# Optimization experiments

Measured on AMD Instinct MI355X. Metric: run time of the kernel, lower is better.

The kernel has to match this reference:

```python
"""Hybrid decoder trunk: 2 layers of Hymba-style parallel head groups with an
mLSTM matrix-memory group (xLSTM) and a short gated convolution group (LFM2),
each followed by a dense SwiGLU FFN. 16 learned meta tokens are prepended
before layer 1 and dropped after the final RMSNorm.

Inputs : x (BATCH, SEQ, D_MODEL) float32 plus per-layer parameters (leading DEPTH axis).
Output : (BATCH, SEQ, D_MODEL)
"""
import jax, jax.numpy as jnp
from jax import lax
import numpy as np

D_MODEL = 2048
BATCH = 8
SEQ = 2048
DEPTH = 2

N_META = 16
MLSTM_W = D_MODEL // 2
CONV_W = D_MODEL - MLSTM_W
MLSTM_HEADS = 4
DV = MLSTM_W // MLSTM_HEADS
DQK = DV // 2
QK_W = MLSTM_HEADS * DQK
CHUNK = 64
CONV_K = 3
D_FF = -(-8 * D_MODEL // (3 * 256)) * 256
GATE_CAP = 15.0
EPS = 1e-6
SPLIT_SIZES = (QK_W, QK_W, MLSTM_W, MLSTM_W, MLSTM_HEADS, MLSTM_HEADS, CONV_W, CONV_W, CONV_W)
D_IN = sum(SPLIT_SIZES)


def rmsnorm(x, w):
    xf = x.astype(jnp.float32)
    y = xf * lax.rsqrt(jnp.mean(xf * xf, axis=-1, keepdims=True) + EPS)
    return (y * w.astype(jnp.float32)).astype(x.dtype)


def mlstm_chunkwise(q, k, v, log_i, log_f):
    """Stabilised chunkwise-parallel mLSTM.
    q, k: [B,H,T,DQK]; v: [B,H,T,DV]; log_i, log_f: [B,H,T]; T multiple of CHUNK.
    Returns h_tilde = (C_t q_t) / max(|n_t . q_t|, 1)  [B,H,T,DV]."""
    b_, h_, t_, _ = q.shape
    nc = t_ // CHUNK

    def to_chunks(a):
        return jnp.moveaxis(a.reshape(a.shape[:2] + (nc, CHUNK) + a.shape[3:]), 2, 0)

    causal = jnp.tril(jnp.ones((CHUNK, CHUNK), dtype=bool))

    def step(carry, inp):
        c_st, n_st, m_st = carry
        qb, kb, vb, li, lf = inp
        b = jnp.cumsum(lf, axis=-1)
        dmat = jnp.where(causal, b[..., :, None] - b[..., None, :] + li[..., None, :], -jnp.inf)
        inter = b + m_st[..., None]
        m_t = jnp.maximum(inter, jnp.max(dmat, axis=-1))
        w_inter = jnp.exp(inter - m_t)
        s_w = jnp.einsum('bhtd,bhsd->bhts', qb, kb) * jnp.exp(dmat - m_t[..., None])
        num = (w_inter[..., None] * jnp.einsum('bhtd,bhde->bhte', qb, c_st)
               + jnp.einsum('bhts,bhse->bhte', s_w, vb))
        den = w_inter * jnp.einsum('bhtd,bhd->bht', qb, n_st) + jnp.sum(s_w, axis=-1)
        h = num / jnp.maximum(jnp.abs(den), jnp.exp(-m_t))[..., None]
        b_end = b[..., -1]
        decay = b_end[..., None] - b + li
        m_new = jnp.maximum(b_end + m_st, jnp.max(decay, axis=-1))
        w_old = jnp.exp(b_end + m_st - m_new)
        w_in = jnp.exp(decay - m_new[..., None])
        c_new = w_old[..., None, None] * c_st + jnp.einsum('bhs,bhsd,bhse->bhde', w_in, kb, vb)
        n_new = w_old[..., None] * n_st + jnp.einsum('bhs,bhsd->bhd', w_in, kb)
        return (c_new, n_new, m_new), h

    init = (jnp.zeros((b_, h_, q.shape[-1], v.shape[-1]), jnp.float32),
            jnp.zeros((b_, h_, q.shape[-1]), jnp.float32),
            jnp.zeros((b_, h_), jnp.float32))
    _, hs = lax.scan(step, init, tuple(map(to_chunks, (q, k, v, log_i, log_f))))
    return jnp.moveaxis(hs, 0, 2).reshape(b_, h_, t_, v.shape[-1])


def mlstm_group(q, k, v, i_raw, f_raw):
    """q,k: [B,L,H,DQK]; v: [B,L,H,DV]; i_raw,f_raw: [B,L,H]. Meta tokens form a
    leading partial chunk: inert positions are prepended so real frames start on a
    chunk boundary."""
    seq_len = q.shape[1]
    pad_front = (-N_META) % CHUNK
    pad_back = (-(pad_front + seq_len)) % CHUNK
    tr = lambda a: jnp.moveaxis(a.astype(jnp.float32), 1, 2)
    q, k, v = tr(q) * (DQK ** -0.5), tr(k), tr(v)
    log_i = tr(GATE_CAP * jnp.tanh(i_raw.astype(jnp.float32) / GATE_CAP))
    log_f = jax.nn.log_sigmoid(tr(GATE_CAP * jnp.tanh(f_raw.astype(jnp.float32) / GATE_CAP)))
    pad4 = ((0, 0), (0, 0), (pad_front, pad_back), (0, 0))
    pad3 = ((0, 0), (0, 0), (pad_front, pad_back))
    q, k, v = jnp.pad(q, pad4), jnp.pad(k, pad4), jnp.pad(v, pad4)
    log_i = jnp.pad(log_i, pad3, constant_values=-jnp.inf)
    log_f = jnp.pad(log_f, pad3)
    h = mlstm_chunkwise(q, k, v, log_i, log_f)
    return h[:, :, pad_front:pad_front + seq_len]


def short_conv_group(u, gate_b, gate_c, conv_w):
    """y = B * causal_depthwise_conv3(C * u); u, gates: [B,L,CONV_W]; conv_w: [CONV_K, CONV_W]."""
    a = gate_c * u
    seq_len = a.shape[1]
    ap = jnp.pad(a, ((0, 0), (CONV_K - 1, 0), (0, 0)))
    conv = sum(ap[:, j:j + seq_len] * conv_w[j] for j in range(CONV_K))
    return gate_b * conv


def setup_inputs(seed: int = 0) -> dict:
    key = jax.random.key(seed)
    ks = jax.random.split(key, 14)
    nrm = lambda k, shape, s: jax.random.normal(k, shape, jnp.float32) * s
    gain = lambda k, shape: 1.0 + 0.02 * jax.random.normal(k, shape, jnp.float32)
    b_i = nrm(ks[4], (DEPTH, MLSTM_HEADS), 0.1)
    b_f = 3.0 + nrm(ks[5], (DEPTH, MLSTM_HEADS), 0.5)
    return {
        "x": nrm(ks[0], (BATCH, SEQ, D_MODEL), 1.0),
        "meta_tokens": nrm(ks[1], (N_META, D_MODEL), 1.0),
        "norm_mix_w": gain(ks[2], (DEPTH, D_MODEL)),
        "w_in": nrm(ks[3], (DEPTH, D_MODEL, D_IN), D_MODEL ** -0.5),
        "b_gates": jnp.concatenate([b_i, b_f], axis=-1),
        "conv_w": nrm(ks[6], (DEPTH, CONV_K, CONV_W), CONV_K ** -0.5),
        "mlstm_norm_w": gain(ks[7], (DEPTH, MLSTM_W)),
        "w_out": nrm(ks[8], (DEPTH, D_MODEL, D_MODEL), D_MODEL ** -0.5),
        "norm_ffn_w": gain(ks[9], (DEPTH, D_MODEL)),
        "w_gate": nrm(ks[10], (DEPTH, D_MODEL, D_FF), D_MODEL ** -0.5),
        "w_up": nrm(ks[11], (DEPTH, D_MODEL, D_FF), D_MODEL ** -0.5),
        "w_down": nrm(ks[12], (DEPTH, D_FF, D_MODEL), D_FF ** -0.5),
        "norm_final_w": gain(ks[13], (D_MODEL,)),
    }


def reference(x, meta_tokens, norm_mix_w, w_in, b_gates, conv_w, mlstm_norm_w, w_out,
              norm_ffn_w, w_gate, w_up, w_down, norm_final_w):
    bsz = x.shape[0]
    meta = jnp.broadcast_to(meta_tokens.astype(x.dtype)[None], (bsz, N_META, D_MODEL))
    h = jnp.concatenate([meta, x], axis=1)
    seq_len = h.shape[1]
    split_points = np.cumsum(SPLIT_SIZES)[:-1].tolist()
    for l in range(DEPTH):
        hn = rmsnorm(h, norm_mix_w[l])
        proj = hn @ w_in[l]
        q, k, v, og, ig, fg, u, gb, gc = jnp.split(proj, split_points, axis=-1)
        ig = ig + b_gates[l, :MLSTM_HEADS]
        fg = fg + b_gates[l, MLSTM_HEADS:]
        hm = mlstm_group(q.reshape(bsz, seq_len, MLSTM_HEADS, DQK),
                         k.reshape(bsz, seq_len, MLSTM_HEADS, DQK),
                         v.reshape(bsz, seq_len, MLSTM_HEADS, DV), ig, fg)
        hm = rmsnorm(hm, mlstm_norm_w[l].reshape(MLSTM_HEADS, 1, DV))
        hm = jnp.moveaxis(hm, 1, 2).reshape(bsz, seq_len, MLSTM_W).astype(h.dtype)
        hm = jax.nn.sigmoid(og) * hm
        hc = short_conv_group(u, gb, gc, conv_w[l])
        h = h + jnp.concatenate([hm, hc], axis=-1) @ w_out[l]
        hf = rmsnorm(h, norm_ffn_w[l])
        h = h + (jax.nn.silu(hf @ w_gate[l]) * (hf @ w_up[l])) @ w_down[l]
    out = rmsnorm(h, norm_final_w)
    return out[:, N_META:]
```

## Files before the change

### kernel.hip

```cpp
#include <hip/hip_runtime.h>
#include <hip/hip_cooperative_groups.h>
#include <cstdio>
#include <cstdint>
namespace cg = cooperative_groups;
namespace pg8 {
#define PG8_LAS __attribute__((address_space(3)))
typedef unsigned short bf16_t;
typedef short bf16x8 __attribute__((ext_vector_type(8)));
typedef float f32x4 __attribute__((ext_vector_type(4)));
typedef unsigned u32x4 __attribute__((ext_vector_type(4)));
constexpr int BM = 256, BK = 64, HALF = 128, HTB = HALF * BK * 2  , STAGE_BYTES = 8 * HTB, NXCD = 8, WGM = 8;

__host__ __device__ __forceinline__ int lds_byte(int r, int c) { const int st = (r >> 4) * 2 + (c >> 5), rr = r & 15, cc = c & 31, ob = rr * 64 + cc * 2; return st * 1024 + (ob ^ (((ob >> 9) & 1) << 5)); }
__host__ __device__ __forceinline__ void stage_rc(int b, int& R, int& C) { const int st = b / 1024, sb = b % 1024, swz = sb ^ (((sb >> 9) & 1) << 5); R = (st >> 1) * 16 + swz / 64; C = (st & 1) * 32 + (swz % 64) / 2; }
__host__ __device__ __forceinline__ int perm32(int rho) { const int n = rho >> 4, i = rho & 15; return 8 * (i >> 2) + 4 * n + (i & 3); }

struct Unit { int pm, pn; };
struct Gemm { const bf16_t* A; const bf16_t* Bt; int M, N, K; };

struct StaticOrder {
    int nM, nN, nwg, G, c;
    __host__ __device__ void init(int M, int N, int G_, int c_) { nM = M / BM; nN = N / BM; nwg = nM * nN; G = G_; c = c_; }
    __host__ __device__ bool next(int i, Unit& u) const {
        const long L = (long)i * G + c; if (L >= nwg) return false;
// ... 57 lines not shown
        if (wr == 1) PG8_BAR;
        PG8_WAIT_V(4); PG8_BAR;
        PG8_STAGE(PG8_SB(1, 0), cB + kstep, voffB); PG8_STAGE(PG8_SA(1, 0), cA + kstep, voffA); PG8_STAGE(PG8_SB(1, 1), cB + hstep + kstep, voffB);
        PG8_WAIT_V(6); PG8_BAR;
    }
    for (;;) {
        const bool has_next = S.next(ui + 1, nxt);
        const char* nA = has_next ? (const char*)g.A + (size_t)nxt.pm * tstep : cA; const char* nB = has_next ? (const char*)g.Bt + (size_t)nxt.pn * tstep : cB;
        for (int t = 0; t < nt; t += 2) {
            const bool last = (t == nt - 2);
            const char* a1 = cA + (size_t)(t + 1) * kstep;
            const char* a2 = last ? nA : cA + (size_t)(t + 2) * kstep; const char* b2 = last ? nB : cB + (size_t)(t + 2) * kstep;
            const char* a3 = a2 + kstep; const char* b3 = b2 + kstep;
            if (last && has_next) S.a_ready(nxt);
            if constexpr (SP2) {
            PG8_LDB(B0, 0, 0); PG8_LDB(B1, 0, 1); PG8_SCHED; PG8_LDA(At, 0, 0); PG8_STAGE(PG8_SA(1, 1), a1 + hstep, voffA);
            PG8_WAIT_V(8); PG8_WAIT_L(0); PG8_BAR; PG8_MMA(0, 0, At, B0); PG8_MMA(0, 1, At, B1); PG8_BAR; PG8_SCHED;
            PG8_LDA(At, 0, 1); PG8_STAGE(PG8_SB(0, 0), b2, voffB); PG8_STAGE(PG8_SB(0, 1), b2 + hstep, voffB); PG8_STAGE(PG8_SA(0, 0), a2, voffA);
            PG8_WAIT_V(8); PG8_WAIT_L(0); PG8_BAR; PG8_MMA(1, 0, At, B0); PG8_MMA(1, 1, At, B1); PG8_BAR; PG8_SCHED;
            PG8_LDB(B0, 1, 0); PG8_LDB(B1, 1, 1); PG8_SCHED; PG8_LDA(At, 1, 0); PG8_STAGE(PG8_SA(0, 1), a2 + hstep, voffA);
            PG8_WAIT_V(8); PG8_WAIT_L(0); PG8_BAR; PG8_MMA(0, 0, At, B0); PG8_MMA(0, 1, At, B1); PG8_BAR; PG8_SCHED;
            PG8_LDA(At, 1, 1); PG8_STAGE(PG8_SB(1, 0), b3, voffB); PG8_STAGE(PG8_SB(1, 1), b3 + hstep, voffB); PG8_STAGE(PG8_SA(1, 0), a3, voffA);
            PG8_WAIT_V(8); PG8_WAIT_L(0); PG8_BAR; PG8_MMA(1, 0, At, B0); PG8_MMA(1, 1, At, B1); PG8_BAR; PG8_SCHED;
            } else {
            PG8_LDB(B0, 0, 0); PG8_SCHED; PG8_LDA(At, 0, 0); PG8_STAGE(PG8_SA(1, 1), a1 + hstep, voffA);
            PG8_WAIT_L(8); PG8_BAR; PG8_WAIT_L(0); PG8_MMA(0, 0, At, B0); PG8_BAR; PG8_SCHED;
            PG8_LDB(B1, 0, 1); PG8_STAGE(PG8_SB(0, 0), b2, voffB);
            PG8_BAR; PG8_WAIT_L(0); PG8_MMA(0, 1, At, B1); PG8_BAR;
            PG8_LDA(At, 0, 1); PG8_STAGE(PG8_SA(0, 0), a2, voffA);
            PG8_BAR; PG8_WAIT_L(0); PG8_MMA(1, 0, At, B0); PG8_BAR; PG8_SCHED;
            PG8_STAGE(PG8_SB(0, 1), b2 + hstep, voffB);
            PG8_WAIT_V(6); PG8_BAR; PG8_MMA(1, 1, At, B1); PG8_BAR;
            PG8_LDB(B0, 1, 0); PG8_SCHED; PG8_LDA(At, 1, 0); PG8_STAGE(PG8_SA(0, 1), a2 + hstep, voffA);
            PG8_WAIT_L(8); PG8_BAR; PG8_WAIT_L(0); PG8_MMA(0, 0, At, B0); PG8_BAR; PG8_SCHED;
            PG8_LDB(B1, 1, 1); PG8_STAGE(PG8_SB(1, 0), b3, voffB);
            PG8_BAR; PG8_WAIT_L(0); PG8_MMA(0, 1, At, B1); PG8_BAR;
            PG8_LDA(At, 1, 1); PG8_STAGE(PG8_SA(1, 0), a3, voffA);
            PG8_BAR; PG8_WAIT_L(0); PG8_MMA(1, 0, At, B0); PG8_BAR; PG8_SCHED;
            PG8_STAGE(PG8_SB(1, 1), b3 + hstep, voffB);
            PG8_WAIT_V(6); PG8_BAR; PG8_MMA(1, 1, At, B1); PG8_BAR;
            }
        }
        if constexpr (ALIGN_EPI) { if (wr == 0) PG8_BAR; }
        if constexpr (!Epi::AFTER_DRAIN) { E(acc, cur, wr, wc, fr, fq); S.done(cur); }
        if (!has_next) break;
#pragma unroll
        for (int a = 0; a < 2; ++a)
#pragma unroll
            for (int b = 0; b < 2; ++b)
#pragma unroll
                for (int m = 0; m < 4; ++m)
#pragma unroll
                    for (int n = 0; n < 2; ++n) acc[a][b][m][n] = (f32x4){0.f, 0.f, 0.f, 0.f};
        cur = nxt; cA = nA; cB = nB; ++ui;
        if constexpr (ALIGN_EPI) { if (wr == 1) PG8_BAR; }
    }
    PG8_WAIT_V(0);
    if constexpr (!ALIGN_EPI) { if (wr == 0) PG8_BAR; }
    PG8_BAR;
    if constexpr (Epi::AFTER_DRAIN) { E.fused(acc, cur, wr, wc, fr, fq, lds, wid, lane); S.done(cur); }
#undef PG8_SA
#undef PG8_SB
#undef PG8_STAGE
#undef PG8_LDA
#undef PG8_LDB
#undef PG8_MMA
#undef PG8_WAIT_V
#undef PG8_WAIT_L
#undef PG8_BAR
#undef PG8_SCHED
}
}

#define LAS __attribute__((address_space(3)))
typedef unsigned short bf16_t;
typedef short bf16x8 __attribute__((ext_vector_type(8)));
typedef short s16x4 __attribute__((ext_vector_type(4)));
typedef float f32x4 __attribute__((ext_vector_type(4)));
typedef unsigned u32x4 __attribute__((ext_vector_type(4)));
typedef unsigned u32x2 __attribute__((ext_vector_type(2)));

constexpr int D = 2048, NB = 8, SEQ = 2048, NMETA = 16, NHEAD = 4, DV = 256, DQK = 128;
constexpr int MREAL = NB * SEQ;
constexpr int MMETA = NB * NMETA;
constexpr int MTOT = MREAL + MMETA;
constexpr int MPAD = 16640;
constexpr int DIN = 6152, NPROJ = 6144, DFF = 5632, NGU = 2 * DFF;
constexpr int C_Q = 0, C_K = 512, C_V = 1024, C_OG = 2048, C_U = 3072, C_GB = 4096, C_GC = 5120;
constexpr float EPS = 1e-6f, GATE_CAP = 15.0f;
constexpr int NCHUNK = 33;

constexpr size_t MiB = 1u << 20;
constexpr size_t SZ_WT_IN = (size_t)NPROJ * D * 2, SZ_WT_OUT = (size_t)D * D * 2, SZ_WT_GU = (size_t)NGU * D * 2, SZ_WT_DN = (size_t)D * DFF * 2;
constexpr size_t WS_WT_IN = 0, WS_WT_OUT = 48 * MiB, WS_WT_GU = 64 * MiB, WS_WT_DN = 152 * MiB;
constexpr size_t WS_XA = 196 * MiB;
constexpr size_t WS_PROJ = 261 * MiB;
constexpr size_t WS_NUM = 456 * MiB;
constexpr size_t WS_HMETA = 489 * MiB;
constexpr size_t WS_LI = 491 * MiB, WS_LF = WS_LI + MiB / 2, WS_DEN = 492 * MiB, WS_MT = WS_DEN + MiB / 2;
constexpr size_t WS_CTL = 493 * MiB, CTL_BYTES = 65536;
constexpr size_t WS_END = 494 * MiB;
static_assert(2 * SZ_WT_IN <= WS_WT_OUT - WS_WT_IN && 2 * SZ_WT_OUT <= WS_WT_GU - WS_WT_OUT && 2 * SZ_WT_GU <= WS_WT_DN - WS_WT_GU && 2 * SZ_WT_DN <= WS_XA - WS_WT_DN, "ws map");
static_assert((size_t)MPAD * D * 2 <= WS_PROJ - WS_XA && (size_t)MPAD * NPROJ * 2 <= WS_NUM - WS_PROJ && (size_t)MPAD * 1024 * 2 <= WS_HMETA - WS_NUM, "ws map");

constexpr int LDS_BYTES = 147456;
constexpr int NWAVES = 8, NTHREADS = 512;

__device__ __forceinline__ unsigned cvt_pk(float lo, float hi) { unsigned r; asm volatile("v_cvt_pk_bf16_f32 %0, %1, %2" : "=v"(r) : "v"(lo), "v"(hi)); return r; }
__device__ __forceinline__ float bf2f(unsigned short b) { return __uint_as_float(((unsigned)b) << 16); }
__device__ __forceinline__ float bflo(unsigned w) { return __uint_as_float(w << 16); }
__device__ __forceinline__ float bfhi(unsigned w) { return __uint_as_float(w & 0xffff0000u); }
__device__ __forceinline__ float wave_sum(float v) {
#pragma unroll
    for (int o = 1; o < 64; o <<= 1) v += __shfl_xor(v, o);
    return v;
}
__device__ __forceinline__ float wave_max(float v) {
#pragma unroll
    for (int o = 1; o < 64; o <<= 1) v = fmaxf(v, __shfl_xor(v, o));
    return v;
}

struct Args {
    const float *x, *meta, *nmw, *win, *bg, *cw, *mnw, *wout, *nfw, *wg, *wu, *wd, *nfin;
    float* out; unsigned char* ws; int ph_lo, ph_hi;
};
static_assert(sizeof(Args) == 15 * 8 + 8, "Args has no padding");

#define GAS __attribute__((address_space(1)))
struct PArgs {
    const GAS float *x, *meta, *nmw, *win, *bg, *cw, *mnw, *wout, *nfw, *wg, *wu, *wd, *nfin;
    GAS float* out; GAS unsigned char* ws;
};
__device__ __forceinline__ GAS float* hrow(const PArgs& a, int m) { return m < MREAL ? a.out + (size_t)m * D : (GAS float*)(a.ws + WS_HMETA) + (size_t)(m - MREAL) * D; }

struct EpiProj {
    static constexpr bool PERM = true, AFTER_DRAIN = false;
    GAS bf16_t* O;
    __device__ __forceinline__ void operator()(const f32x4 (&acc)[2][2][4][2], const pg8::Unit& u, int wr, int wc, int fr, int fq) const {
        const int row0 = u.pm * 256 + wr * 64 + fr, colt = u.pn * 256;
        const float sc = (colt < C_K) ? 0.08838834764831845f : 1.0f;
        const int col0 = colt + wc * 32 + 8 * fq;
#pragma unroll
        for (int ai = 0; ai < 2; ++ai)
#pragma unroll
            for (int m = 0; m < 4; ++m) { GAS bf16_t* rowp = O + (size_t)(row0 + ai * 128 + m * 16) * NPROJ + col0;
#pragma unroll
                for (int bj = 0; bj < 2; ++bj) { const f32x4 v0 = acc[ai][bj][m][0] * sc, v1 = acc[ai][bj][m][1] * sc;
                    u32x4 w; w.x = cvt_pk(v0[0], v0[1]); w.y = cvt_pk(v0[2], v0[3]); w.z = cvt_pk(v1[0], v1[1]); w.w = cvt_pk(v1[2], v1[3]);
                    *(GAS u32x4*)(rowp + bj * 128) = w; } }
    }
};
struct EpiResid {
    static constexpr bool PERM = false, AFTER_DRAIN = false;
    GAS float* out; GAS float* hmeta;
    __device__ __forceinline__ void operator()(const f32x4 (&acc)[2][2][4][2], const pg8::Unit& u, int wr, int wc, int fr, int fq) const {
        GAS float* hb = (u.pm < MREAL / 256) ? out + (size_t)u.pm * 256 * D : hmeta;
        const int r0 = wr * 64 + fr, col0 = u.pn * 256 + wc * 32 + 4 * fq;
#pragma unroll
        for (int ai = 0; ai < 2; ++ai)
#pragma unroll
            for (int m = 0; m < 4; ++m) { GAS float* rowp = hb + (size_t)(r0 + ai * 128 + m * 16) * D + col0;
                f32x4 old[2][2];
#pragma unroll
                for (int bj = 0; bj < 2; ++bj)
#pragma unroll
                    for (int n = 0; n < 2; ++n) old[bj][n] = *(const GAS f32x4*)(rowp + bj * 128 + n * 16);
#pragma unroll
                for (int bj = 0; bj < 2; ++bj)
// ... 104 lines not shown
}
__device__ __forceinline__ void weights_phase(const PArgs& a, LAS unsigned char* lds, int wave, int lane) {
    LAS float* scr = (LAS float*)(lds + wave * 16384);
    const int gw = blockIdx.x * NWAVES + wave, NGW = gridDim.x * NWAVES;
    constexpr int I_IN = 32 * 192, I_OUT = 32 * 64, I_G = 32 * 176, I_DN = 88 * 64, I_LAYER = I_IN + I_OUT + 2 * I_G + I_DN;
    for (int it = gw; it < 2 * I_LAYER; it += NGW) {
        const int l = it / I_LAYER; int r = it - l * I_LAYER;
        if (r < I_IN) { const int kb = r / 192, nb = r % 192, d0 = nb * 32; tr_item(a.win + (size_t)l * D * DIN, DIN, kb * 64, d0 + (d0 >= 3072 ? 8 : 0), (GAS bf16_t*)(a.ws + WS_WT_IN + l * SZ_WT_IN), D, d0, scr, lane); continue; } r -= I_IN;
        if (r < I_OUT) { const int kb = r / 64, nb = r % 64; tr_item(a.wout + (size_t)l * D * D, D, kb * 64, nb * 32, (GAS bf16_t*)(a.ws + WS_WT_OUT + l * SZ_WT_OUT), D, nb * 32, scr, lane); continue; } r -= I_OUT;
        if (r < I_G) { const int kb = r / 176, nb = r % 176, n0 = nb * 32; tr_item(a.wg + (size_t)l * D * DFF, DFF, kb * 64, n0, (GAS bf16_t*)(a.ws + WS_WT_GU + l * SZ_WT_GU), D, (n0 >> 7) * 256 + (n0 & 127), scr, lane); continue; } r -= I_G;
        if (r < I_G) { const int kb = r / 176, nb = r % 176, n0 = nb * 32; tr_item(a.wu + (size_t)l * D * DFF, DFF, kb * 64, n0, (GAS bf16_t*)(a.ws + WS_WT_GU + l * SZ_WT_GU), D, (n0 >> 7) * 256 + 128 + (n0 & 127), scr, lane); continue; } r -= I_G;
        { const int kb = r / 64, nb = r % 64; tr_item(a.wd + (size_t)l * DFF * D, D, kb * 64, nb * 32, (GAS bf16_t*)(a.ws + WS_WT_DN + l * SZ_WT_DN), DFF, nb * 32, scr, lane); }
    }
}

template <int MODE>
__device__ __forceinline__ void norm_phase(const PArgs& a, int layer, LAS unsigned char* lds, int wave, int lane) {
    const GAS float* nw = MODE <= 1 ? a.nmw + layer * D : (MODE == 2 ? a.nfw + layer * D : a.nfin);
    LAS float* WG = (LAS float*)lds;
    if (MODE <= 1) {
        const GAS float* wsrc = a.win + (size_t)layer * D * DIN + 3072;
        for (int k = wave * 64 + lane; k < D; k += NTHREADS) { const f32x4 g0 = *(const GAS f32x4*)(wsrc + (size_t)k * DIN), g1 = *(const GAS f32x4*)(wsrc + (size_t)k * DIN + 4);
            WG[0 * D + k] = g0[0]; WG[1 * D + k] = g0[1]; WG[2 * D + k] = g0[2]; WG[3 * D + k] = g0[3]; WG[4 * D + k] = g1[0]; WG[5 * D + k] = g1[1]; WG[6 * D + k] = g1[2]; WG[7 * D + k] = g1[3]; }
        __syncthreads();
    }
    GAS bf16_t* XA = (GAS bf16_t*)(a.ws + WS_XA); GAS float* LI = (GAS float*)(a.ws + WS_LI); GAS float* LF = (GAS float*)(a.ws + WS_LF);
    const int gw = blockIdx.x * NWAVES + wave, NGW = gridDim.x * NWAVES;
    f32x4 w[8];
#pragma unroll
    for (int j = 0; j < 8; ++j) w[j] = *((const GAS f32x4*)nw + lane + 64 * j);
    for (int m = gw; m < (MODE == 3 ? MREAL : MTOT); m += NGW) {
        const GAS float* src = MODE == 0 ? (m < MREAL ? a.x + (size_t)m * D : a.meta + (size_t)((m - MREAL) & 15) * D) : hrow(a, m);
        f32x4 v[8]; float ss = 0.f;
#pragma unroll
        for (int j = 0; j < 8; ++j) { v[j] = *((const GAS f32x4*)src + lane + 64 * j); ss += (v[j][0] * v[j][0] + v[j][1] * v[j][1]) + (v[j][2] * v[j][2] + v[j][3] * v[j][3]); }
        if (MODE == 0) { GAS float* hp = hrow(a, m);
#pragma unroll
            for (int j = 0; j < 8; ++j) *((GAS f32x4*)hp + lane + 64 * j) = v[j]; }
        const float rstd = rsqrtf(wave_sum(ss) * (1.0f / D) + EPS);
#pragma unroll
        for (int j = 0; j < 8; ++j) v[j] = v[j] * rstd * w[j];
        if (MODE == 3) { GAS float* op = a.out + (size_t)m * D;
#pragma unroll
            for (int j = 0; j < 8; ++j) *((GAS f32x4*)op + lane + 64 * j) = v[j];
        } else { GAS bf16_t* op = XA + (size_t)m * D;
#pragma unroll
            for (int j = 0; j < 8; ++j) { u32x2 o; o.x = cvt_pk(v[j][0], v[j][1]); o.y = cvt_pk(v[j][2], v[j][3]); *((GAS u32x2*)op + lane + 64 * j) = o; } }
        if (MODE <= 1) {
            float mine = 0.f;
#pragma unroll
            for (int g = 0; g < 8; ++g) { float s = 0.f;
#pragma unroll
                for (int j = 0; j < 8; ++j) { const f32x4 wg = *((const LAS f32x4*)(WG + g * D) + lane + 64 * j); s += (v[j][0] * wg[0] + v[j][1] * wg[1]) + (v[j][2] * wg[2] + v[j][3] * wg[3]); }
                s = wave_sum(s); mine = (lane == g) ? s : mine; }
            if (lane < 8) { const float raw = mine + a.bg[layer * 8 + lane]; const float e2 = __expf(raw * (2.0f / GATE_CAP)); const float cp = GATE_CAP * (e2 - 1.0f) / (e2 + 1.0f);
                if (lane < 4) LI[m * 4 + lane] = cp; else LF[m * 4 + lane - 4] = fminf(cp, 0.f) - __logf(1.0f + __expf(-fabsf(cp))); }
        }
    }
}

__device__ __forceinline__ bf16x8 pack8(const f32x4& x, const f32x4& y) {
    u32x4 w; w.x = cvt_pk(x[0], x[1]); w.y = cvt_pk(x[2], x[3]); w.z = cvt_pk(y[0], y[1]); w.w = cvt_pk(y[2], y[3]); return __builtin_bit_cast(bf16x8, w);
}
typedef short v4i16_t __attribute__((ext_vector_type(4)));
__device__ __forceinline__ s16x4 lds_tr(LAS unsigned char* p) { return __builtin_bit_cast(s16x4, __builtin_amdgcn_ds_read_tr16_b64_v4i16((LAS v4i16_t*)p)); }
#define MFMA16(x, y, c) __builtin_amdgcn_mfma_f32_16x16x32_bf16((x), (y), (c), 0, 0, 0)
constexpr int KIMG_STRIDE = 288, KIMG_BYTES = 64 * KIMG_STRIDE, MWAVE_BYTES = 2 * KIMG_BYTES + 1024;
constexpr int MLSTM_WAVES = 3;

__device__ __forceinline__ void mlstm_item(const PArgs& a, int bh, int sl, LAS unsigned char* kbase, int lane_in) {
    const GAS bf16_t* proj = (const GAS bf16_t*)(a.ws + WS_PROJ);
    const GAS float* LI = (const GAS float*)(a.ws + WS_LI); const GAS float* LF = (const GAS float*)(a.ws + WS_LF);
    GAS bf16_t* NUM = (GAS bf16_t*)(a.ws + WS_NUM); GAS float* DEN = (GAS float*)(a.ws + WS_DEN); GAS float* MT = (GAS float*)(a.ws + WS_MT);
    LAS float* sc = (LAS float*)(kbase + 2 * KIMG_BYTES);
    const int b = bh >> 2, hd = bh & 3;
    const bool den_item = (sl == 16);
    int lane = lane_in; asm volatile("" : "+v"(lane));
    int fr = lane & 15, fq = lane >> 4;
    int vcol = C_V + hd * 256 + (den_item ? 0 : sl * 16) + fr;
    f32x4 C[8];
#pragma unroll
    for (int i = 0; i < 8; ++i) C[i] = (f32x4){0.f, 0.f, 0.f, 0.f};
    float m_st = 0.f;
#define ROWOF(cc, p) ((cc) == 0 ? (MREAL + b * 16 + ((p) < 48 ? 0 : (p) - 48)) : (b * SEQ + ((cc) - 1) * 64 + (p)))
    unsigned vpre[8]; float lfpre, lipre; bf16x8 qpre[4];
#define K_DMA(cc, buf) do { LAS unsigned char* kd_ = kbase + (buf) * KIMG_BYTES; \
        _Pragma("unroll") for (int j = 0; j < 18; ++j) { const int g_ = j * 64 + lane, row_ = g_ / 18, col_ = g_ - row_ * 18; \
            const GAS bf16_t* src_ = proj + (size_t)ROWOF(cc, row_) * NPROJ + C_K + hd * 128 + (col_ < 16 ? col_ : 15) * 8; \
            __builtin_amdgcn_global_load_lds((const GAS unsigned*)src_, (LAS unsigned*)(kd_ + j * 1024), 16, 0, 0); } } while (0)
#define LOAD_CHUNK(cc) do { \
        _Pragma("unroll") for (int i = 0; i < 8; ++i) { const int s0_ = 32 * (i >> 2) + 16 * ((i >> 1) & 1) + 4 * fq + 2 * (i & 1); \
            const unsigned lo_ = den_item ? 0u : (unsigned)proj[(size_t)ROWOF(cc, s0_) * NPROJ + vcol], hi_ = den_item ? 0u : (unsigned)proj[(size_t)ROWOF(cc, s0_ + 1) * NPROJ + vcol]; vpre[i] = lo_ | (hi_ << 16); } \
        { const int rl_ = ROWOF(cc, lane); lfpre = LF[rl_ * 4 + hd]; lipre = LI[rl_ * 4 + hd]; } } while (0)
#define LOAD_Q(cc, tb_) do { const GAS bf16_t* rp_ = proj + (size_t)ROWOF(cc, (tb_) * 16 + fr) * NPROJ + C_Q + hd * 128 + fq * 4; \
        _Pragma("unroll") for (int kc = 0; kc < 4; ++kc) { const s16x4 lo_ = *(const GAS s16x4*)(rp_ + 32 * kc), hi_ = *(const GAS s16x4*)(rp_ + 32 * kc + 16); qpre[kc] = __builtin_shufflevector(lo_, hi_, 0, 1, 2, 3, 4, 5, 6, 7); } } while (0)
    K_DMA(0, 0); LOAD_CHUNK(0); LOAD_Q(0, 0);
    asm volatile("s_waitcnt vmcnt(0)" ::: "memory");
#pragma unroll 1
    for (int c = 0; c < NCHUNK; ++c) {
        const int cn = c + 1 < NCHUNK ? c + 1 : c;
        asm volatile("" : "+v"(lane)); fr = lane & 15; fq = lane >> 4; vcol = C_V + hd * 256 + (den_item ? 0 : sl * 16) + fr;
        float w_old, m_new;
        {
            float lf = lfpre, li = lipre;
            if (c == 0 && lane < 48) { lf = 0.f; li = -1e30f; }
            float bc = lf;
#pragma unroll
            for (int o = 1; o < 64; o <<= 1) { const float t = __shfl_up(bc, o); bc += (lane >= o) ? t : 0.f; }
            const float b_end = __shfl(bc, 63);
            const float decay = b_end - bc + li;
            m_new = fmaxf(b_end + m_st, wave_max(decay));
            w_old = __expf(b_end + m_st - m_new);
            sc[lane] = li - bc; sc[64 + lane] = __expf(decay - m_new); sc[128 + lane] = bc;
        }
        LAS unsigned char* kimg = kbase + (c & 1) * KIMG_BYTES;
        K_DMA(cn, (c + 1) & 1);
        unsigned vraw[8];
#pragma unroll
        for (int i = 0; i < 8; ++i) vraw[i] = vpre[i];
        asm volatile("s_waitcnt lgkmcnt(0)" ::: "memory");
        LOAD_CHUNK(cn);
        bf16x8 vf[2], wvf[2];
#pragma unroll
        for (int ks = 0; ks < 2; ++ks) { float vv[8]; u32x4 vw;
#pragma unroll
            for (int h = 0; h < 2; ++h) { const f32x4 wi = *(const LAS f32x4*)(sc + 64 + 32 * ks + 16 * h + 4 * fq);
                unsigned w0 = vraw[4 * ks + 2 * h], w1 = vraw[4 * ks + 2 * h + 1];
                if (den_item) { w0 = w1 = (fr == 0) ? 0x3F803F80u : 0u; }
                vw[2 * h] = w0; vw[2 * h + 1] = w1;
                vv[4 * h + 0] = bflo(w0) * wi[0]; vv[4 * h + 1] = bfhi(w0) * wi[1]; vv[4 * h + 2] = bflo(w1) * wi[2]; vv[4 * h + 3] = bfhi(w1) * wi[3]; }
            vf[ks] = __builtin_bit_cast(bf16x8, vw);
            wvf[ks] = pack8((f32x4){vv[0], vv[1], vv[2], vv[3]}, (f32x4){vv[4], vv[5], vv[6], vv[7]}); }
        bf16x8 cf[4];
#pragma unroll
        for (int kc = 0; kc < 4; ++kc) cf[kc] = pack8(C[2 * kc], C[2 * kc + 1]);
#pragma unroll
        for (int tb = 0; tb < 4; ++tb) {
            const int t = tb * 16 + fr;
            bf16x8 qf[4];
#pragma unroll
            for (int kc = 0; kc < 4; ++kc) qf[kc] = qpre[kc];
            if (tb < 3) LOAD_Q(c, tb + 1); else LOAD_Q(cn, 0);
            f32x4 S[4];
#pragma unroll
            for (int sb = 0; sb < 4; ++sb) { f32x4 acc = (f32x4){0.f, 0.f, 0.f, 0.f}; const LAS unsigned char* kp = kimg + (sb * 16 + fr) * KIMG_STRIDE + fq * 8;
#pragma unroll
                for (int kc = 0; kc < 4; ++kc) { const s16x4 lo = *(const LAS s16x4*)(kp + 64 * kc), hi = *(const LAS s16x4*)(kp + 64 * kc + 32);
                    acc = MFMA16(__builtin_shufflevector(lo, hi, 0, 1, 2, 3, 4, 5, 6, 7), qf[kc], acc); }
                S[sb] = acc; }
            const float bt = sc[128 + t];
            f32x4 gs[4];
#pragma unroll
            for (int sb = 0; sb < 4; ++sb) gs[sb] = *(const LAS f32x4*)(sc + sb * 16 + 4 * fq);
            float dmax = -1e30f;
#pragma unroll
            for (int sb = 0; sb < 4; ++sb)
#pragma unroll
                for (int jj = 0; jj < 4; ++jj) { const int s = sb * 16 + fq * 4 + jj; const float d = (s <= t) ? bt + gs[sb][jj] : -1e30f; dmax = fmaxf(dmax, d); }
            dmax = fmaxf(dmax, __shfl_xor(dmax, 16)); dmax = fmaxf(dmax, __shfl_xor(dmax, 32));
            const float inter = bt + m_st, mt = fmaxf(inter, dmax);
            sc[192 + t] = __expf(inter - mt);
#pragma unroll
            for (int sb = 0; sb < 4; ++sb)
#pragma unroll
                for (int jj = 0; jj < 4; ++jj) { const int s = sb * 16 + fq * 4 + jj; const float e = (s <= t) ? __expf(bt + gs[sb][jj] - mt) : 0.f; S[sb][jj] *= e; }
            f32x4 nm = (f32x4){0.f, 0.f, 0.f, 0.f};
#pragma unroll
            for (int kc = 0; kc < 4; ++kc) nm = MFMA16(qf[kc], cf[kc], nm);
            nm = nm * *(const LAS f32x4*)(sc + 192 + tb * 16 + 4 * fq);
#pragma unroll
            for (int ks = 0; ks < 2; ++ks) nm = MFMA16(pack8(S[2 * ks], S[2 * ks + 1]), vf[ks], nm);
            if (tb == 2) asm volatile("s_waitcnt vmcnt(0)" ::: "memory");
#pragma unroll
            for (int jj = 0; jj < 4; ++jj) { const int tt = tb * 16 + fq * 4 + jj;
                if (c > 0 || tt >= 48) { const int row = ROWOF(c, tt);
                    if (!den_item) NUM[(size_t)row * 1024 + hd * 256 + sl * 16 + fr] = (bf16_t)(cvt_pk(nm[jj], 0.f) & 0xffffu);
                    else if (fr == 0) DEN[row * 4 + hd] = nm[jj]; } }
            if (den_item && fq == 0 && (c > 0 || t >= 48)) MT[ROWOF(c, t) * 4 + hd] = mt;
        }
#pragma unroll
        for (int dt = 0; dt < 8; ++dt) { f32x4 cc = C[dt] * w_old;
#pragma unroll
            for (int ks = 0; ks < 2; ++ks) { LAS unsigned char* tp = kimg + (32 * ks + 4 * fq + (fr >> 2)) * KIMG_STRIDE + (dt * 16 + 4 * (fr & 3)) * 2;
                const s16x4 lo = lds_tr(tp), hi = lds_tr(tp + 16 * KIMG_STRIDE);
                cc = MFMA16(__builtin_shufflevector(lo, hi, 0, 1, 2, 3, 4, 5, 6, 7), wvf[ks], cc); }
            C[dt] = cc; }
        m_st = m_new;
        asm volatile("s_waitcnt lgkmcnt(0)" ::: "memory");
    }
#undef ROWOF
#undef LOAD_CHUNK
#undef K_DMA
#undef LOAD_Q
}
__device__ __forceinline__ void mlstm_phase(const PArgs& a, LAS unsigned char* lds, int wave, int lane) {
    if (wave >= MLSTM_WAVES) return;
    LAS unsigned char* kbase = lds + wave * MWAVE_BYTES;
    for (int it = wave * (int)gridDim.x + (int)blockIdx.x; it < 32 * 17; it += MLSTM_WAVES * (int)gridDim.x) mlstm_item(a, it / 17, it % 17, kbase, lane);
}

__device__ __forceinline__ void cat_phase(const PArgs& a, int layer, int wave, int lane) {
    const GAS bf16_t* proj = (const GAS bf16_t*)(a.ws + WS_PROJ); const GAS bf16_t* NUM = (const GAS bf16_t*)(a.ws + WS_NUM);
    const GAS float* DEN = (const GAS float*)(a.ws + WS_DEN); const GAS float* MT = (const GAS float*)(a.ws + WS_MT);
    GAS bf16_t* XA = (GAS bf16_t*)(a.ws + WS_XA);
    const GAS float* mnw = a.mnw + layer * 1024; const GAS float* cw = a.cw + layer * 3 * 1024;
    const int gw = blockIdx.x * NWAVES + wave, NGW = gridDim.x * NWAVES;
    for (int m = gw; m < MTOT; m += NGW) {
        int p1, p2;
        if (m < MREAL) { const int t = m & (SEQ - 1), b = m >> 11; p1 = t >= 1 ? m - 1 : MREAL + b * 16 + 15; p2 = t >= 2 ? m - 2 : MREAL + b * 16 + 14 + t; }
        else { const int j = (m - MREAL) & 15; p1 = j >= 1 ? m - 1 : -1; p2 = j >= 2 ? m - 2 : -1; }
        const GAS bf16_t* pr = proj + (size_t)m * NPROJ; const GAS bf16_t* pr1 = proj + (size_t)(p1 < 0 ? m : p1) * NPROJ; const GAS bf16_t* pr2 = proj + (size_t)(p2 < 0 ? m : p2) * NPROJ;
        const float z1 = p1 < 0 ? 0.f : 1.f, z2 = p2 < 0 ? 0.f : 1.f;
#pragma unroll
        for (int j = 0; j < 4; ++j) {
            const int c = lane * 4 + 256 * j;
            const u32x2 nv = *(const GAS u32x2*)(NUM + (size_t)m * 1024 + c);
            const float den = DEN[m * 4 + j], mt = MT[m * 4 + j];
            const float sc = 1.0f / fmaxf(fabsf(den), __expf(-mt));
            float h0 = bflo(nv.x) * sc, h1 = bfhi(nv.x) * sc, h2 = bflo(nv.y) * sc, h3 = bfhi(nv.y) * sc;
            const float r = rsqrtf(wave_sum((h0 * h0 + h1 * h1) + (h2 * h2 + h3 * h3)) * (1.0f / DV) + EPS);
            const f32x4 w4 = *(const GAS f32x4*)(mnw + c);
            const u32x2 ogv = *(const GAS u32x2*)(pr + C_OG + c);
            const float s0 = 1.0f / (1.0f + __expf(-bflo(ogv.x))), s1 = 1.0f / (1.0f + __expf(-bfhi(ogv.x))), s2 = 1.0f / (1.0f + __expf(-bflo(ogv.y))), s3 = 1.0f / (1.0f + __expf(-bfhi(ogv.y)));
            u32x2 o; o.x = cvt_pk(s0 * h0 * r * w4[0], s1 * h1 * r * w4[1]); o.y = cvt_pk(s2 * h2 * r * w4[2], s3 * h3 * r * w4[3]);
            *(GAS u32x2*)(XA + (size_t)m * D + c) = o;
            const u32x2 u0 = *(const GAS u32x2*)(pr + C_U + c), g0 = *(const GAS u32x2*)(pr + C_GC + c), gb = *(const GAS u32x2*)(pr + C_GB + c);
            const u32x2 u1 = *(const GAS u32x2*)(pr1 + C_U + c), g1 = *(const GAS u32x2*)(pr1 + C_GC + c), u2 = *(const GAS u32x2*)(pr2 + C_U + c), g2 = *(const GAS u32x2*)(pr2 + C_GC + c);
            const f32x4 k0 = *(const GAS f32x4*)(cw + c), k1 = *(const GAS f32x4*)(cw + 1024 + c), k2 = *(const GAS f32x4*)(cw + 2048 + c);
            float cv[4];
            cv[0] = z2 * bflo(u2.x) * bflo(g2.x) * k0[0] + z1 * bflo(u1.x) * bflo(g1.x) * k1[0] + bflo(u0.x) * bflo(g0.x) * k2[0];
            cv[1] = z2 * bfhi(u2.x) * bfhi(g2.x) * k0[1] + z1 * bfhi(u1.x) * bfhi(g1.x) * k1[1] + bfhi(u0.x) * bfhi(g0.x) * k2[1];
            cv[2] = z2 * bflo(u2.y) * bflo(g2.y) * k0[2] + z1 * bflo(u1.y) * bflo(g1.y) * k1[2] + bflo(u0.y) * bflo(g0.y) * k2[2];
            cv[3] = z2 * bfhi(u2.y) * bfhi(g2.y) * k0[3] + z1 * bfhi(u1.y) * bfhi(g1.y) * k1[3] + bfhi(u0.y) * bfhi(g0.y) * k2[3];
            u32x2 oc; oc.x = cvt_pk(bflo(gb.x) * cv[0], bfhi(gb.x) * cv[1]); oc.y = cvt_pk(bflo(gb.y) * cv[2], bfhi(gb.y) * cv[3]);
            *(GAS u32x2*)(XA + (size_t)m * D + 1024 + c) = oc;
        }
    }
}

#ifndef MK_PER_PHASE
#define MK_PER_PHASE 0
#endif

__device__ __forceinline__ PArgs launder(const Args& s) { Args r = s;
    asm volatile("" : "+s"(r.x), "+s"(r.meta), "+s"(r.nmw), "+s"(r.win), "+s"(r.bg), "+s"(r.cw), "+s"(r.mnw), "+s"(r.wout), "+s"(r.nfw), "+s"(r.wg), "+s"(r.wu), "+s"(r.wd), "+s"(r.nfin), "+s"(r.out), "+s"(r.ws));
    PArgs q; q.x = (const GAS float*)r.x; q.meta = (const GAS float*)r.meta; q.nmw = (const GAS float*)r.nmw; q.win = (const GAS float*)r.win; q.bg = (const GAS float*)r.bg; q.cw = (const GAS float*)r.cw;
    q.mnw = (const GAS float*)r.mnw; q.wout = (const GAS float*)r.wout; q.nfw = (const GAS float*)r.nfw; q.wg = (const GAS float*)r.wg; q.wu = (const GAS float*)r.wu; q.wd = (const GAS float*)r.wd; q.nfin = (const GAS float*)r.nfin;
    q.out = (GAS float*)r.out; q.ws = (GAS unsigned char*)r.ws;
    return q; }
constexpr int N_PHASES = 17;

__global__ void __launch_bounds__(NTHREADS, 2) hymba_fwd(Args a_in) {
    extern __shared__ __attribute__((aligned(16))) unsigned char lds_raw[];
    LAS unsigned char* lds = (LAS unsigned char*)lds_raw;
    const int wave = __builtin_amdgcn_readfirstlane(threadIdx.x >> 6);
#define LANE() ({ int l_; asm volatile("v_mbcnt_lo_u32_b32 %0, -1, 0\n\tv_mbcnt_hi_u32_b32 %0, -1, %0" : "=v"(l_)); l_; })
    const int G = gridDim.x, bid = blockIdx.x;
    const int lo = a_in.ph_lo, hi = a_in.ph_hi;
    volatile LAS unsigned* MISC = (volatile LAS unsigned*)(lds + 131072);
    XcdBarrier bar; bar.bar = (unsigned*)(a_in.ws + WS_CTL); bar.x = 0; bar.st = MISC + 8;
    if (hi - lo > 1) { if (threadIdx.x < 64) MISC[threadIdx.x] = 0u; __syncthreads(); bar = xcd_barrier_post((unsigned*)(a_in.ws + WS_CTL), MISC + 8); }
#define IN(k) (lo <= (k) && (k) < hi)
#ifndef PROBE
#define PROBE 0
#endif
#define DUP(n) for (int rep_ = 0; rep_ < ((PROBE == (n)) ? 2 : 1); ++rep_)
#define SEAM(k) do { if (IN(k) && IN((k) + 1)) { if ((k) == 0) cg::this_grid().sync(); else xcd_barrier(bar); if (PROBE == 9) xcd_barrier(bar); } } while (0)
    if (IN(0)) { const PArgs a = launder(a_in); DUP(1) { weights_phase(a, lds, wave, LANE()); __syncthreads(); } norm_phase<0>(a, 0, lds, wave, LANE()); __syncthreads(); }
    SEAM(0);
#pragma unroll
    for (int l = 0; l < 2; ++l) {
        const int p0 = 1 + 8 * l;
        if (IN(p0 + 0)) DUP(2) { const PArgs a = launder(a_in); pg8::Gemm g{(const bf16_t*)(const unsigned char*)(a.ws + WS_XA), (const bf16_t*)(const unsigned char*)(a.ws + WS_WT_IN + l * SZ_WT_IN), MPAD, NPROJ, D}; pg8::StaticOrder S; S.init(MPAD, NPROJ, G, bid);
            EpiProj E{(GAS bf16_t*)(a.ws + WS_PROJ)}; pg8::gemm_phase<EpiProj, pg8::StaticOrder, true, true>(lds, g, S, E, wave); }
        SEAM(p0 + 0);
        if (IN(p0 + 1)) DUP(3) { const PArgs a = launder(a_in); mlstm_phase(a, lds, wave, LANE()); __syncthreads(); }
        SEAM(p0 + 1);
        if (IN(p0 + 2)) DUP(4) { const PArgs a = launder(a_in); cat_phase(a, l, wave, LANE()); }
        SEAM(p0 + 2);
        if (IN(p0 + 3)) { const PArgs a = launder(a_in); pg8::Gemm g{(const bf16_t*)(const unsigned char*)(a.ws + WS_XA), (const bf16_t*)(const unsigned char*)(a.ws + WS_WT_OUT + l * SZ_WT_OUT), MPAD, D, D}; pg8::StaticOrder S; S.init(MPAD, D, G, bid);
            EpiResid E{a.out, (GAS float*)(a.ws + WS_HMETA)}; pg8::gemm_phase<EpiResid, pg8::StaticOrder, true, true>(lds, g, S, E, wave); }
        SEAM(p0 + 3);
        if (IN(p0 + 4)) DUP(5) { const PArgs a = launder(a_in); norm_phase<2>(a, l, lds, wave, LANE()); }
        SEAM(p0 + 4);
        if (IN(p0 + 5)) DUP(6) { const PArgs a = launder(a_in); pg8::Gemm g{(const bf16_t*)(const unsigned char*)(a.ws + WS_XA), (const bf16_t*)(const unsigned char*)(a.ws + WS_WT_GU + l * SZ_WT_GU), MPAD, NGU, D}; pg8::StaticOrder S; S.init(MPAD, NGU, G, bid);
            EpiSwiglu E{(GAS bf16_t*)(a.ws + WS_PROJ)}; pg8::gemm_phase<EpiSwiglu, pg8::StaticOrder, true, true>(lds, g, S, E, wave); }
        SEAM(p0 + 5);
        if (IN(p0 + 6)) { const PArgs a = launder(a_in); pg8::Gemm g{(const bf16_t*)(const unsigned char*)(a.ws + WS_PROJ), (const bf16_t*)(const unsigned char*)(a.ws + WS_WT_DN + l * SZ_WT_DN), MPAD, D, DFF}; pg8::StaticOrder S; S.init(MPAD, D, G, bid);
            EpiResid E{a.out, (GAS float*)(a.ws + WS_HMETA)}; pg8::gemm_phase<EpiResid, pg8::StaticOrder, true, true>(lds, g, S, E, wave); }
        SEAM(p0 + 6);
        if (IN(p0 + 7)) { const PArgs a = launder(a_in); if (l == 0) { norm_phase<1>(a, 1, lds, wave, LANE()); __syncthreads(); } else norm_phase<3>(a, 0, lds, wave, LANE()); }
        if (l == 0) SEAM(p0 + 7);
    }
#undef IN
#undef SEAM
}

extern "C" void kernel_launch(void* const* d_in, const int* in_sizes, int n_in, void* d_out, int out_size, void* d_ws, size_t ws_size, hipStream_t stream) {
    static int grid = 0;
    if (grid == 0) {
        if (n_in != 13 || in_sizes[0] != MREAL * D || out_size != MREAL * D || ws_size < WS_END) {
            fprintf(stderr, "kernel_launch: unexpected shapes (n_in %d, in0 %d, out %d, ws %zu; need ws >= %zu); nothing launched\n", n_in, n_in > 0 ? in_sizes[0] : -1, out_size, ws_size, (size_t)WS_END); grid = -1; return; }
        int dev = 0, cus = 0, per_cu = 0;
        hipGetDevice(&dev); hipDeviceGetAttribute(&cus, hipDeviceAttributeMultiprocessorCount, dev);
        if (hipFuncSetAttribute((const void*)hymba_fwd, hipFuncAttributeMaxDynamicSharedMemorySize, LDS_BYTES) != hipSuccess) { fprintf(stderr, "kernel_launch: hipFuncSetAttribute failed\n"); grid = -1; return; }
        if (hipOccupancyMaxActiveBlocksPerMultiprocessor(&per_cu, (const void*)hymba_fwd, NTHREADS, LDS_BYTES) != hipSuccess || per_cu < 1) { fprintf(stderr, "kernel_launch: occupancy query says %d\n", per_cu); per_cu = 1; }
        (void)hipGetLastError();
        grid = cus * per_cu;
    }
    if (grid < 0) return;
    Args a{};
    a.x = (const float*)d_in[0]; a.meta = (const float*)d_in[1]; a.nmw = (const float*)d_in[2]; a.win = (const float*)d_in[3]; a.bg = (const float*)d_in[4]; a.cw = (const float*)d_in[5];
    a.mnw = (const float*)d_in[6]; a.wout = (const float*)d_in[7]; a.nfw = (const float*)d_in[8]; a.wg = (const float*)d_in[9]; a.wu = (const float*)d_in[10]; a.wd = (const float*)d_in[11]; a.nfin = (const float*)d_in[12];
    a.out = (float*)d_out; a.ws = (unsigned char*)d_ws;
#if MK_PER_PHASE
    for (int p = 0; p < N_PHASES; ++p) { a.ph_lo = p; a.ph_hi = p + 1; hipLaunchKernelGGL(hymba_fwd, dim3(grid), dim3(NTHREADS), LDS_BYTES, stream, a); }
#else
    a.ph_lo = 0; a.ph_hi = N_PHASES;
    if (hipMemsetAsync((char*)d_ws + WS_CTL, 0, CTL_BYTES, stream) != hipSuccess) { fprintf(stderr, "kernel_launch: memset failed\n"); return; }
    void* args[] = {&a};
    hipError_t e = hipLaunchCooperativeKernel((const void*)hymba_fwd, dim3(grid), dim3(NTHREADS), args, LDS_BYTES, stream);
    if (e != hipSuccess) fprintf(stderr, "kernel_launch: cooperative launch failed: %s (grid %d)\n", hipGetErrorString(e), grid);
#endif
}
```

Baseline: 4.420 ms.

## Compute shared meta-token rows once and handle them with dedicated mini GEMMs

The meta-token prefix is identical for every batch element, so only one set of 16 meta rows is kept instead of eight. The main GEMMs now run over the real rows only (MREAL, a multiple of 256), and a new MFMA-based mini GEMM with a cross-wave reduction in LDS computes the 16 meta rows for each projection. The mLSTM and conv phases read the shared meta rows for every batch element. This removes the padded 256-row tail tile from each large GEMM but adds a thin, likely bandwidth-bound extra pass over every weight matrix after each GEMM.

```diff
diff --git a/kernel.hip b/kernel.hip
--- a/kernel.hip
+++ b/kernel.hip
@@ -163,9 +163,9 @@
 
 constexpr int D = 2048, NB = 8, SEQ = 2048, NMETA = 16, NHEAD = 4, DV = 256, DQK = 128;
 constexpr int MREAL = NB * SEQ;
-constexpr int MMETA = NB * NMETA;
+constexpr int MMETA = NMETA;
 constexpr int MTOT = MREAL + MMETA;
-constexpr int MPAD = 16640;
+constexpr int MPAD = MTOT;
 constexpr int DIN = 6152, NPROJ = 6144, DFF = 5632, NGU = 2 * DFF;
 constexpr int C_Q = 0, C_K = 512, C_V = 1024, C_OG = 2048, C_U = 3072, C_GB = 4096, C_GC = 5120;
 constexpr float EPS = 1e-6f, GATE_CAP = 15.0f;
@@ -436,7 +436,7 @@
 #pragma unroll
     for (int i = 0; i < 8; ++i) C[i] = (f32x4){0.f, 0.f, 0.f, 0.f};
     float m_st = 0.f;
-#define ROWOF(cc, p) ((cc) == 0 ? (MREAL + b * 16 + ((p) < 48 ? 0 : (p) - 48)) : (b * SEQ + ((cc) - 1) * 64 + (p)))
+#define ROWOF(cc, p) ((cc) == 0 ? (MREAL + ((p) < 48 ? 0 : (p) - 48)) : (b * SEQ + ((cc) - 1) * 64 + (p)))
     unsigned vpre[8]; float lfpre, lipre; bf16x8 qpre[4];
 #define K_DMA(cc, buf) do { LAS unsigned char* kd_ = kbase + (buf) * KIMG_BYTES; \
         _Pragma("unroll") for (int j = 0; j < 18; ++j) { const int g_ = j * 64 + lane, row_ = g_ / 18, col_ = g_ - row_ * 18; \
@@ -527,10 +527,10 @@
             if (tb == 2) asm volatile("s_waitcnt vmcnt(0)" ::: "memory");
 #pragma unroll
             for (int jj = 0; jj < 4; ++jj) { const int tt = tb * 16 + fq * 4 + jj;
-                if (c > 0 || tt >= 48) { const int row = ROWOF(c, tt);
+                if (c > 0 || (tt >= 48 && b == 0)) { const int row = ROWOF(c, tt);
                     if (!den_item) NUM[(size_t)row * 1024 + hd * 256 + sl * 16 + fr] = (bf16_t)(cvt_pk(nm[jj], 0.f) & 0xffffu);
                     else if (fr == 0) DEN[row * 4 + hd] = nm[jj]; } }
-            if (den_item && fq == 0 && (c > 0 || t >= 48)) MT[ROWOF(c, t) * 4 + hd] = mt;
+            if (den_item && fq == 0 && (c > 0 || (t >= 48 && b == 0))) MT[ROWOF(c, t) * 4 + hd] = mt;
         }
 #pragma unroll
         for (int dt = 0; dt < 8; ++dt) { f32x4 cc = C[dt] * w_old;
@@ -551,6 +551,52 @@
     if (wave >= MLSTM_WAVES) return;
     LAS unsigned char* kbase = lds + wave * MWAVE_BYTES;
     for (int it = wave * (int)gridDim.x + (int)blockIdx.x; it < 32 * 17; it += MLSTM_WAVES * (int)gridDim.x) mlstm_item(a, it / 17, it % 17, kbase, lane);
+}
+
+
+template <int NSTEP>
+__device__ __forceinline__ f32x4 mini_dot(const GAS bf16_t* Ar, const GAS bf16_t* Br) {
+    f32x4 acc = (f32x4){0.f, 0.f, 0.f, 0.f};
+#pragma unroll
+    for (int s0 = 0; s0 < NSTEP; s0 += 8) { constexpr int dummy = 0; (void)dummy; bf16x8 av[8], bv[8];
+#pragma unroll
+        for (int i = 0; i < 8; ++i) if (s0 + i < NSTEP) { av[i] = *(const GAS bf16x8*)(Ar + 32 * (s0 + i)); bv[i] = *(const GAS bf16x8*)(Br + 32 * (s0 + i)); }
+#pragma unroll
+        for (int i = 0; i < 8; ++i) if (s0 + i < NSTEP) acc = MFMA16(bv[i], av[i], acc); }
+    return acc;
+}
+template <int WHICH>
+__device__ __forceinline__ void mini_gemm(const PArgs& a, int l, LAS unsigned char* lds, int wave, int lane) {
+    const int fr = lane & 15, fq = lane >> 4, G = gridDim.x;
+    const GAS bf16_t* XA = (const GAS bf16_t*)(a.ws + WS_XA); GAS bf16_t* PROJ = (GAS bf16_t*)(a.ws + WS_PROJ); GAS float* hm = (GAS float*)(a.ws + WS_HMETA);
+    LAS f32x4* red = (LAS f32x4*)lds;
+    constexpr int NT = WHICH == 1 ? NPROJ / 16 : (WHICH == 3 ? DFF / 16 : D / 16);
+    constexpr int K = WHICH == 4 ? DFF : D, KS = K / 8, NSTEP = KS / 32;
+    for (int t = (int)blockIdx.x; t < NT; t += G) {
+        const int n0 = t * 16;
+        const GAS bf16_t* Ar = (WHICH == 4 ? (const GAS bf16_t*)PROJ : XA) + (size_t)(MREAL + fr) * K + wave * KS + 8 * fq;
+        const GAS bf16_t* Wt = (const GAS bf16_t*)(a.ws + (WHICH == 1 ? WS_WT_IN + l * SZ_WT_IN : WHICH == 2 ? WS_WT_OUT + l * SZ_WT_OUT : WHICH == 3 ? WS_WT_GU + l * SZ_WT_GU : WS_WT_DN + l * SZ_WT_DN));
+        const int r0 = WHICH == 3 ? (n0 >> 7) * 256 + (n0 & 127) : n0;
+        red[wave * 64 + lane] = mini_dot<NSTEP>(Ar, Wt + (size_t)(r0 + fr) * K + wave * KS + 8 * fq);
+        if (WHICH == 3) red[512 + wave * 64 + lane] = mini_dot<NSTEP>(Ar, Wt + (size_t)(r0 + 128 + fr) * K + wave * KS + 8 * fq);
+        __syncthreads();
+        if (wave == 0) {
+            f32x4 acc = red[lane], up = (f32x4){0.f, 0.f, 0.f, 0.f};
+#pragma unroll
+            for (int w = 1; w < 8; ++w) acc = acc + red[w * 64 + lane];
+            if (WHICH == 3) { up = red[512 + lane];
+#pragma unroll
+                for (int w = 1; w < 8; ++w) up = up + red[512 + w * 64 + lane]; }
+            if (WHICH == 1) { if (n0 < C_K) acc = acc * 0.08838834764831845f;
+                u32x2 o; o.x = cvt_pk(acc[0], acc[1]); o.y = cvt_pk(acc[2], acc[3]); *(GAS u32x2*)(PROJ + (size_t)(MREAL + fr) * NPROJ + n0 + 4 * fq) = o; }
+            if (WHICH == 2 || WHICH == 4) { GAS f32x4* hp = (GAS f32x4*)(hm + (size_t)fr * D + n0 + 4 * fq); *hp = *hp + acc; }
+            if (WHICH == 3) { float r[4];
+#pragma unroll
+                for (int j = 0; j < 4; ++j) r[j] = acc[j] * up[j] * __builtin_amdgcn_rcpf(1.0f + __expf(-acc[j]));
+                u32x2 o; o.x = cvt_pk(r[0], r[1]); o.y = cvt_pk(r[2], r[3]); *(GAS u32x2*)(PROJ + (size_t)(MREAL + fr) * DFF + n0 + 4 * fq) = o; }
+        }
+        __syncthreads();
+    }
 }
 
 __device__ __forceinline__ void cat_phase(const PArgs& a, int layer, int wave, int lane) {
@@ -561,7 +607,7 @@
     const int gw = blockIdx.x * NWAVES + wave, NGW = gridDim.x * NWAVES;
     for (int m = gw; m < MTOT; m += NGW) {
         int p1, p2;
-        if (m < MREAL) { const int t = m & (SEQ - 1), b = m >> 11; p1 = t >= 1 ? m - 1 : MREAL + b * 16 + 15; p2 = t >= 2 ? m - 2 : MREAL + b * 16 + 14 + t; }
+        if (m < MREAL) { const int t = m & (SEQ - 1); p1 = t >= 1 ? m - 1 : MREAL + 15; p2 = t >= 2 ? m - 2 : MREAL + 14 + t; }
         else { const int j = (m - MREAL) & 15; p1 = j >= 1 ? m - 1 : -1; p2 = j >= 2 ? m - 2 : -1; }
         const GAS bf16_t* pr = proj + (size_t)m * NPROJ; const GAS bf16_t* pr1 = proj + (size_t)(p1 < 0 ? m : p1) * NPROJ; const GAS bf16_t* pr2 = proj + (size_t)(p2 < 0 ? m : p2) * NPROJ;
         const float z1 = p1 < 0 ? 0.f : 1.f, z2 = p2 < 0 ? 0.f : 1.f;
@@ -625,23 +671,23 @@
 #pragma unroll
     for (int l = 0; l < 2; ++l) {
         const int p0 = 1 + 8 * l;
-        if (IN(p0 + 0)) DUP(2) { const PArgs a = launder(a_in); pg8::Gemm g{(const bf16_t*)(const unsigned char*)(a.ws + WS_XA), (const bf16_t*)(const unsigned char*)(a.ws + WS_WT_IN + l * SZ_WT_IN), MPAD, NPROJ, D}; pg8::StaticOrder S; S.init(MPAD, NPROJ, G, bid);
-            EpiProj E{(GAS bf16_t*)(a.ws + WS_PROJ)}; pg8::gemm_phase<EpiProj, pg8::StaticOrder, true, true>(lds, g, S, E, wave); }
+        if (IN(p0 + 0)) DUP(2) { const PArgs a = launder(a_in); pg8::Gemm g{(const bf16_t*)(const unsigned char*)(a.ws + WS_XA), (const bf16_t*)(const unsigned char*)(a.ws + WS_WT_IN + l * SZ_WT_IN), MREAL, NPROJ, D}; pg8::StaticOrder S; S.init(MREAL, NPROJ, G, bid);
+            EpiProj E{(GAS bf16_t*)(a.ws + WS_PROJ)}; pg8::gemm_phase<EpiProj, pg8::StaticOrder, true, true>(lds, g, S, E, wave); mini_gemm<1>(a, l, lds, wave, LANE()); }
         SEAM(p0 + 0);
         if (IN(p0 + 1)) DUP(3) { const PArgs a = launder(a_in); mlstm_phase(a, lds, wave, LANE()); __syncthreads(); }
         SEAM(p0 + 1);
         if (IN(p0 + 2)) DUP(4) { const PArgs a = launder(a_in); cat_phase(a, l, wave, LANE()); }
         SEAM(p0 + 2);
-        if (IN(p0 + 3)) { const PArgs a = launder(a_in); pg8::Gemm g{(const bf16_t*)(const unsigned char*)(a.ws + WS_XA), (const bf16_t*)(const unsigned char*)(a.ws + WS_WT_OUT + l * SZ_WT_OUT), MPAD, D, D}; pg8::StaticOrder S; S.init(MPAD, D, G, bid);
-            EpiResid E{a.out, (GAS float*)(a.ws + WS_HMETA)}; pg8::gemm_phase<EpiResid, pg8::StaticOrder, true, true>(lds, g, S, E, wave); }
+        if (IN(p0 + 3)) { const PArgs a = launder(a_in); pg8::Gemm g{(const bf16_t*)(const unsigned char*)(a.ws + WS_XA), (const bf16_t*)(const unsigned char*)(a.ws + WS_WT_OUT + l * SZ_WT_OUT), MREAL, D, D}; pg8::StaticOrder S; S.init(MREAL, D, G, bid);
+            EpiResid E{a.out, (GAS float*)(a.ws + WS_HMETA)}; pg8::gemm_phase<EpiResid, pg8::StaticOrder, true, true>(lds, g, S, E, wave); mini_gemm<2>(a, l, lds, wave, LANE()); }
         SEAM(p0 + 3);
         if (IN(p0 + 4)) DUP(5) { const PArgs a = launder(a_in); norm_phase<2>(a, l, lds, wave, LANE()); }
         SEAM(p0 + 4);
-        if (IN(p0 + 5)) DUP(6) { const PArgs a = launder(a_in); pg8::Gemm g{(const bf16_t*)(const unsigned char*)(a.ws + WS_XA), (const bf16_t*)(const unsigned char*)(a.ws + WS_WT_GU + l * SZ_WT_GU), MPAD, NGU, D}; pg8::StaticOrder S; S.init(MPAD, NGU, G, bid);
-            EpiSwiglu E{(GAS bf16_t*)(a.ws + WS_PROJ)}; pg8::gemm_phase<EpiSwiglu, pg8::StaticOrder, true, true>(lds, g, S, E, wave); }
+        if (IN(p0 + 5)) DUP(6) { const PArgs a = launder(a_in); pg8::Gemm g{(const bf16_t*)(const unsigned char*)(a.ws + WS_XA), (const bf16_t*)(const unsigned char*)(a.ws + WS_WT_GU + l * SZ_WT_GU), MREAL, NGU, D}; pg8::StaticOrder S; S.init(MREAL, NGU, G, bid);
+            EpiSwiglu E{(GAS bf16_t*)(a.ws + WS_PROJ)}; pg8::gemm_phase<EpiSwiglu, pg8::StaticOrder, true, true>(lds, g, S, E, wave); mini_gemm<3>(a, l, lds, wave, LANE()); }
         SEAM(p0 + 5);
-        if (IN(p0 + 6)) { const PArgs a = launder(a_in); pg8::Gemm g{(const bf16_t*)(const unsigned char*)(a.ws + WS_PROJ), (const bf16_t*)(const unsigned char*)(a.ws + WS_WT_DN + l * SZ_WT_DN), MPAD, D, DFF}; pg8::StaticOrder S; S.init(MPAD, D, G, bid);
-            EpiResid E{a.out, (GAS float*)(a.ws + WS_HMETA)}; pg8::gemm_phase<EpiResid, pg8::StaticOrder, true, true>(lds, g, S, E, wave); }
+        if (IN(p0 + 6)) { const PArgs a = launder(a_in); pg8::Gemm g{(const bf16_t*)(const unsigned char*)(a.ws + WS_PROJ), (const bf16_t*)(const unsigned char*)(a.ws + WS_WT_DN + l * SZ_WT_DN), MREAL, D, DFF}; pg8::StaticOrder S; S.init(MREAL, D, G, bid);
+            EpiResid E{a.out, (GAS float*)(a.ws + WS_HMETA)}; pg8::gemm_phase<EpiResid, pg8::StaticOrder, true, true>(lds, g, S, E, wave); mini_gemm<4>(a, l, lds, wave, LANE()); }
         SEAM(p0 + 6);
         if (IN(p0 + 7)) { const PArgs a = launder(a_in); if (l == 0) { norm_phase<1>(a, 1, lds, wave, LANE()); __syncthreads(); } else norm_phase<3>(a, 0, lds, wave, LANE()); }
         if (l == 0) SEAM(p0 + 7);
```

New measurement: 4.131 ms. -6.6%, faster.
